# Performance work log

Measured on AMD Instinct MI355X. Metric: run time of the kernel, lower is better.

The kernel has to match this reference:

```python
import math
import jax
import jax.numpy as jnp
from jax import lax
import numpy as np

D_MODEL = 1024
BATCH = 8
SEQ = 4096
DEPTH = 4

CTX_LEN = 256
GRID_W = 64
HEAD_DIM = 64
DN_HEADS = 4
GA_HEADS = 4
GA_KV_HEADS = 2
WA_HEADS = 4
WA_KV_HEADS = 2
FT_GROUPS = 4
FT_GROUP_DIM = 64
D_MIX = (DN_HEADS + GA_HEADS + WA_HEADS) * HEAD_DIM + FT_GROUPS * FT_GROUP_DIM
DN_DIM = DN_HEADS * HEAD_DIM
DN_COLS = 4 * DN_DIM + 4 * DN_HEADS
GA_COLS = (GA_HEADS + 2 * GA_KV_HEADS) * HEAD_DIM
WA_COLS = (WA_HEADS + 2 * WA_KV_HEADS) * HEAD_DIM
FT_COLS = FT_GROUPS * FT_GROUP_DIM
IN_COLS = DN_COLS + GA_COLS + WA_COLS + FT_COLS
CONV_W = 3
DN_CHUNK = 64
Q_BLOCK = 128
WINDOW = 128
ROPE_THETA = 10000.0
FFN_HIDDEN = 256 * math.ceil(8 * D_MODEL / (3 * 256))
N_MOD = 6
EPS = 1e-6
NEG_INF = -1e30


def _split(t, sizes):
    return jnp.split(t, [int(s) for s in np.cumsum(sizes)[:-1]], axis=-1)


def rms_norm(t, gain):
    tf = t.astype(jnp.float32)
    y = tf * lax.rsqrt(jnp.mean(tf * tf, -1, keepdims=True) + EPS)
    return (y * gain.astype(jnp.float32)).astype(t.dtype)


def l2_normalize(t):
    return t * lax.rsqrt(jnp.sum(t * t, -1, keepdims=True) + EPS)


def modulate(h, shift, scale):
    return h * (1 + scale) + shift


def swiglu(h, w_gate, w_up, w_down):
    return (jax.nn.silu(h @ w_gate) * (h @ w_up)) @ w_down


def axial_rope(n_tokens):
    rows = n_tokens // GRID_W
    row = jnp.repeat(jnp.arange(rows, dtype=jnp.float32), GRID_W)
    col = jnp.tile(jnp.arange(GRID_W, dtype=jnp.float32), rows)
    n_freq = HEAD_DIM // 4
    inv_freq = ROPE_THETA ** (-jnp.arange(n_freq, dtype=jnp.float32) / n_freq)
    ang = jnp.concatenate([row[:, None] * inv_freq, col[:, None] * inv_freq], -1)
    return jnp.cos(ang), jnp.sin(ang)


def apply_rope(t, cos, sin):
    tf = t.astype(jnp.float32)
    t1, t2 = tf[..., :HEAD_DIM // 2], tf[..., HEAD_DIM // 2:]
    cs, sn = cos[:, None, :], sin[:, None, :]
    return jnp.concatenate([t1 * cs - t2 * sn, t1 * sn + t2 * cs], -1).astype(t.dtype)


def short_conv(t, w):
    r = CONV_W // 2
    n = t.shape[1]
    tp = jnp.pad(t, ((0, 0), (r, r), (0, 0)))
    out = tp[:, 0:n] * w[0]
    for j in range(1, CONV_W):
        out = out + tp[:, j:j + n] * w[j]
    return out


def deltanet_prep(p, conv_w, A_log, dt_bias):
    B, S, _ = p.shape
    qkv, z, a, b = _split(p, [3 * DN_DIM, DN_DIM, 2 * DN_HEADS, 2 * DN_HEADS])
    qkv = jax.nn.silu(short_conv(qkv, conv_w)).astype(jnp.float32)
    q, k, v = [t.reshape(B, S, DN_HEADS, HEAD_DIM) for t in jnp.split(qkv, 3, -1)]
    q = l2_normalize(q) * HEAD_DIM ** -0.5
    k = l2_normalize(k)
    a = a.astype(jnp.float32).reshape(B, S, 2, DN_HEADS)
    b = b.astype(jnp.float32).reshape(B, S, 2, DN_HEADS)
    g = -jnp.exp(A_log.astype(jnp.float32)) * jax.nn.softplus(a + dt_bias.astype(jnp.float32))
    beta = jax.nn.sigmoid(b)
    return q, k, v, g, beta, z


def gated_delta_chunked(q, k, v, g, beta, state0):
    B, S, H, dk = q.shape
    dv = v.shape[-1]
    C = DN_CHUNK
    N = S // C

    def chunks(t):
        t = t.reshape((B, N, C, H) + t.shape[3:])
        return jnp.moveaxis(t, (1, 3), (0, 2))

    qc, kc, vc, gc, bc = [chunks(t) for t in (q, k, v, g, beta)]
    gcum = jnp.cumsum(gc, -1)
    idx = jnp.arange(C)
    incl = idx[:, None] >= idx[None, :]
    strict = idx[:, None] > idx[None, :]
    decay = jnp.exp(jnp.where(incl, gcum[..., :, None] - gcum[..., None, :], NEG_INF))
    kb = kc * bc[..., None]
    a_mat = jnp.where(strict, jnp.einsum('nbhid,nbhjd->nbhij', kb, kc) * decay, 0.0)
    rhs = jnp.concatenate([vc * bc[..., None], kb * jnp.exp(gcum)[..., None]], -1)
    sol = lax.linalg.triangular_solve(a_mat, rhs, left_side=True, lower=True, unit_diagonal=True)
    u, w = sol[..., :dv], sol[..., dv:]
    intra = jnp.where(incl, jnp.einsum('nbhid,nbhjd->nbhij', qc, kc) * decay, 0.0)
    q_dec = qc * jnp.exp(gcum)[..., None]
    k_dec = kc * jnp.exp(gcum[..., -1:] - gcum)[..., None]
    g_end = jnp.exp(gcum[..., -1])

    def step(state, xs):
        q_i, a_i, u_i, w_i, k_i, ge_i = xs
        v_new = u_i - jnp.einsum('bhcd,bhde->bhce', w_i, state)
        o_i = jnp.einsum('bhcd,bhde->bhce', q_i, state) + jnp.einsum('bhij,bhje->bhie', a_i, v_new)
        state = state * ge_i[..., None, None] + jnp.einsum('bhcd,bhce->bhde', k_i, v_new)
        return state, o_i

    state, o = lax.scan(step, state0, (q_dec, intra, u, w, k_dec, g_end))
    o = jnp.moveaxis(o, (0, 2), (1, 3)).reshape(B, S, H, dv)
    return o, state


def _flip(t, direction):
    return jnp.flip(t, 1) if direction == 1 else t


def gated_head_out(o, z, norm_g):
    B, S = o.shape[:2]
    zh = z.reshape(B, S, DN_HEADS, HEAD_DIM).astype(jnp.float32)
    return (rms_norm(o, norm_g) * jax.nn.silu(zh)).reshape(B, S, DN_DIM).astype(z.dtype)


def deltanet_mixer(p, pc, conv_w, A_log, dt_bias, norm_g, with_ctx):
    q, k, v, g, beta, z = deltanet_prep(p, conv_w, A_log, dt_bias)
    qc, kc, vc, gc, bc, zc = deltanet_prep(pc, conv_w, A_log, dt_bias)
    zero = jnp.zeros((p.shape[0], DN_HEADS, HEAD_DIM, HEAD_DIM), jnp.float32)
    o_lat, o_ctx = [], []
    for d in range(2):
        oc, state = gated_delta_chunked(_flip(qc, d), _flip(kc, d), _flip(vc, d),
                                        _flip(gc[:, :, d], d), _flip(bc[:, :, d], d), zero)
        ol, _ = gated_delta_chunked(_flip(q, d), _flip(k, d), _flip(v, d),
                                    _flip(g[:, :, d], d), _flip(beta[:, :, d], d), state)
        o_lat.append(_flip(ol, d))
        o_ctx.append(_flip(oc, d))
    y = gated_head_out(o_lat[0] + o_lat[1], z, norm_g)
    yc = gated_head_out(o_ctx[0] + o_ctx[1], zc, norm_g) if with_ctx else None
    return y, yc


def attn_heads(p, n_q, n_kv, q_gain, k_gain, rope):
    B, S, _ = p.shape
    q, k, v = _split(p, [n_q * HEAD_DIM, n_kv * HEAD_DIM, n_kv * HEAD_DIM])
    q = rms_norm(q.reshape(B, S, n_q, HEAD_DIM), q_gain)
    k = rms_norm(k.reshape(B, S, n_kv, HEAD_DIM), k_gain)
    v = v.reshape(B, S, n_kv, HEAD_DIM)
    if rope is not None:
        q = apply_rope(q, *rope)
        k = apply_rope(k, *rope)
    return q, k, v


def context_attention(qc, kc, vc, sink=None):
    B, L, Hq, d = qc.shape
    Hkv = kc.shape[2]
    G = Hq // Hkv
    qg = qc.reshape(B, L, Hkv, G, d)
    s = jnp.einsum('bqhgd,bkhd->bhgqk', qg, kc, preferred_element_type=jnp.float32) * d ** -0.5
    if sink is not None:
        sink_col = jnp.broadcast_to(sink.reshape(1, Hkv, G, 1, 1).astype(jnp.float32), s.shape[:-1] + (1,))
        s = jnp.concatenate([s, sink_col], -1)
    p = jax.nn.softmax(s, -1)[..., :L].astype(vc.dtype)
    return jnp.einsum('bhgqk,bkhd->bqhgd', p, vc).reshape(B, L, Hq * d)


def global_attention(q, k, v, kc, vc):
    B, S, Hq, d = q.shape
    Hkv = k.shape[2]
    G = Hq // Hkv
    nb = S // Q_BLOCK
    keys = jnp.concatenate([kc, k], 1)
    vals = jnp.concatenate([vc, v], 1)
    qb = jnp.moveaxis(q.reshape(B, nb, Q_BLOCK, Hkv, G, d), 1, 0)

    def one_block(qi):
        s = jnp.einsum('bqhgd,bkhd->bhgqk', qi, keys, preferred_element_type=jnp.float32) * d ** -0.5
        p = jax.nn.softmax(s, -1).astype(vals.dtype)
        return jnp.einsum('bhgqk,bkhd->bqhgd', p, vals)

    o = lax.map(one_block, qb)
    return jnp.moveaxis(o, 0, 1).reshape(B, S, Hq * d)


def window_attention(q, k, v, kc, vc, sink):
    B, S, Hq, d = q.shape
    Hkv = k.shape[2]
    G = Hq // Hkv
    L = kc.shape[1]
    nb = S // Q_BLOCK
    band = 3 * Q_BLOCK

    def bands(t):
        tp = jnp.pad(t, ((0, 0), (Q_BLOCK, Q_BLOCK), (0, 0), (0, 0))).reshape(B, nb + 2, Q_BLOCK, Hkv, d)
        return jnp.concatenate([tp[:, :-2], tp[:, 1:-1], tp[:, 2:]], axis=2)

    kb, vb = bands(k), bands(v)
    qb = q.reshape(B, nb, Q_BLOCK, Hkv, G, d)
    scale = d ** -0.5
    s_loc = jnp.einsum('bnqhgd,bnkhd->bnhgqk', qb, kb, preferred_element_type=jnp.float32) * scale
    s_ctx = jnp.einsum('bnqhgd,bkhd->bnhgqk', qb, kc, preferred_element_type=jnp.float32) * scale
    qpos = jnp.arange(nb)[:, None] * Q_BLOCK + jnp.arange(Q_BLOCK)[None]
    kpos = jnp.arange(nb)[:, None] * Q_BLOCK - Q_BLOCK + jnp.arange(band)[None]
    valid = ((jnp.abs(qpos[:, :, None] - kpos[:, None, :]) <= WINDOW)
             & (kpos[:, None, :] >= 0) & (kpos[:, None, :] < S))
    s_loc = jnp.where(valid[None, :, None, None], s_loc, NEG_INF)
    sink_col = jnp.broadcast_to(sink.reshape(1, 1, Hkv, G, 1, 1).astype(jnp.float32), s_loc.shape[:-1] + (1,))
    p = jax.nn.softmax(jnp.concatenate([s_loc, s_ctx, sink_col], -1), -1).astype(v.dtype)
    o = (jnp.einsum('bnhgqk,bnkhd->bnqhgd', p[..., :band], vb)
         + jnp.einsum('bnhgqk,bkhd->bnqhgd', p[..., band:band + L], vc))
    return o.reshape(B, S, Hq * d)


def fourier_mix(u):
    B, S, _ = u.shape
    uf = u.astype(jnp.float32).reshape(B, S, FT_GROUPS, FT_GROUP_DIM)
    y = jnp.fft.fft2(uf, axes=(1, 3), norm='ortho').real
    return y.reshape(B, S, FT_COLS).astype(u.dtype)


def hybrid_mixer(p, pc, rope, conv_w, A_log, dt_bias, dn_norm_g, ga_qn, ga_kn, wa_qn, wa_kn, sink, with_ctx):
    p_dn, p_ga, p_wa, p_ft = _split(p, [DN_COLS, GA_COLS, WA_COLS, FT_COLS])
    c_dn, c_ga, c_wa, c_ft = _split(pc, [DN_COLS, GA_COLS, WA_COLS, FT_COLS])
    y_dn, yc_dn = deltanet_mixer(p_dn, c_dn, conv_w, A_log, dt_bias, dn_norm_g, with_ctx)
    q1, k1, v1 = attn_heads(p_ga, GA_HEADS, GA_KV_HEADS, ga_qn, ga_kn, rope)
    qc1, kc1, vc1 = attn_heads(c_ga, GA_HEADS, GA_KV_HEADS, ga_qn, ga_kn, None)
    y_ga = global_attention(q1, k1, v1, kc1, vc1)
    q2, k2, v2 = attn_heads(p_wa, WA_HEADS, WA_KV_HEADS, wa_qn, wa_kn, rope)
    qc2, kc2, vc2 = attn_heads(c_wa, WA_HEADS, WA_KV_HEADS, wa_qn, wa_kn, None)
    y_wa = window_attention(q2, k2, v2, kc2, vc2, sink)
    y_ft = fourier_mix(p_ft)
    y = jnp.concatenate([y_dn, y_ga, y_wa, y_ft], -1)
    if not with_ctx:
        return y, None
    yc = jnp.concatenate([yc_dn, context_attention(qc1, kc1, vc1),
                          context_attention(qc2, kc2, vc2, sink), fourier_mix(c_ft)], -1)
    return y, yc

# ... rest of the reference not shown
```

## Files before the change

### kernel.hip

```cpp
#include <hip/hip_runtime.h>
#include <hip/hip_cooperative_groups.h>
#include <stdint.h>
#include <stdio.h>
namespace cg = cooperative_groups;

typedef unsigned short bf16_t;
typedef short bf16x8 __attribute__((ext_vector_type(8)));
typedef short bf16x4 __attribute__((ext_vector_type(4)));
typedef float f32x4 __attribute__((ext_vector_type(4)));
typedef unsigned u32x4 __attribute__((ext_vector_type(4)));
#define DI __device__ __forceinline__
#define MFMA16(a, b, c) __builtin_amdgcn_mfma_f32_16x16x32_bf16((a), (b), (c), 0, 0, 0)

constexpr int NB = 8, SEQ = 4096, LC = 256, TB = 4352, T = NB * TB, DM = 1024, PW = 2064, HID = 2816, NCH = 68;
constexpr int NIN_PAD = 2560;
constexpr float EPS = 1e-6f;
constexpr float LOG2E = 1.4426950408889634f;

constexpr size_t OFF_MOD = 0;
constexpr size_t OFF_ROPEC = 1u << 20;
constexpr size_t OFF_ROPES = OFF_ROPEC + 524288;
constexpr size_t OFF_CS64 = OFF_ROPES + 524288;
constexpr size_t OFF_ADFTC = OFF_CS64 + 16384;
constexpr size_t OFF_CTR = OFF_ADFTC + 262144;
// ... 221 lines not shown
    const int cur = t & 1;
    if (t + 1 < nt) G8_STAGE(Ab, Bb, cur ^ 1, t + 1);
    G8_COMPUTE(cur);
    WAIT_V(0);
    __syncthreads();
  }
  gemm_epilogue<MODE>(p, l, acc, m0, n0, wr, wc, fr, fq, (const LAS float*)(lds + 131072));
}

struct GTile { int m0, n0, kb, nk, atomic; };
template <int MODE>
DI bool gemm_next_tile(int k, int nM, int nN, int Kit, GTile& g, bool skipctx = false) {
  const int ntl = nM * nN, per = ntl >> 3;
  const int nb8 = gridDim.x >> 3, xcd = blockIdx.x & 7, j = blockIdx.x >> 3;
  const int R = per / nb8, rem = per - R * nb8;
  int loc;
  g.kb = 0; g.nk = Kit; g.atomic = 0;
  if (k < R) loc = k * nb8 + j;
  else if (k == R && rem > 0) {
    int S = 1;
    if (false) { S = nb8 / rem; while (S > 1 && (Kit % S)) --S; }
    if (j >= rem * S) return false;
    loc = R * nb8 + j / S;
    if (S > 1) { g.nk = Kit / S; g.kb = (j % S) * g.nk; g.atomic = 1; }
  } else return false;
  const int L = xcd * per + loc;
  const int nig = 8 * nN, gid = L / nig, fm = gid * 8, gsz = (nM - fm) < 8 ? (nM - fm) : 8;
  int pm = fm + ((L % nig) % gsz);
  if (skipctx) pm += pm / 16 + 1;
  g.m0 = pm * 256;
  g.n0 = ((L % nig) / gsz) * 256;
  return true;
}

template <int MODE>
DI void gemm_phase(const Params& p, int l, const bf16_t* A, int lda, const bf16_t* Bt, int ldb, int K, int nM, int nN, LAS char* lds, bool skipctx = false) {
  G8_SETUP();
  const int Kit = K >> 6;
  GTile cur, nxt;
  bool have = gemm_next_tile<MODE>(0, nM, nN, Kit, cur, skipctx);
  if (have) G8_STAGE(A + (size_t)cur.m0 * lda, Bt + (size_t)cur.n0 * ldb, 0, cur.kb);
  for (int k = 0; have; ++k) {
    const bool hn = gemm_next_tile<MODE>(k + 1, nM, nN, Kit, nxt, skipctx);
    f32x4 acc[8][4];
#pragma unroll
    for (int i = 0; i < 8; ++i)
#pragma unroll
      for (int j = 0; j < 4; ++j) acc[i][j] = f32x4{0.f, 0.f, 0.f, 0.f};
    const bf16_t* Ab = A + (size_t)cur.m0 * lda;
    const bf16_t* Bb = Bt + (size_t)cur.n0 * ldb;
    LAS float* cst = (LAS float*)(lds + 131072 + (k & 1) * 4096);
    if (MODE == EP_P || MODE == EP_GU) {
      const float* rss = (const float*)(p.ws + (MODE == EP_P ? OFF_RSS1 : OFF_RSS2));
      const float* bias = (const float*)(p.ws + (MODE == EP_P ? OFF_BIAS1 : OFF_BIAS2)) + ((size_t)(l * 9 + bidx_of(cur.m0))) * (MODE == EP_P ? 2560 : 5632);
      cst[tid] = tid < 256 ? rss[cur.m0 + tid] : bias[cur.n0 + tid - 256];
    }
    if (MODE == EP_RES1 || MODE == EP_RES2) {
      const float* mrow = modrow(p, l, cur.m0);
      const int c = cur.n0 + (tid & 255);
      if (tid < 256) cst[256 + tid] = mrow[(MODE == EP_RES1 ? 2048 : 5120) + c];
      else {
        const float* ng = (MODE == EP_RES1) ? p.norm2_g + l * 1024 : p.norm1_g + (l < 3 ? l + 1 : 0) * 1024;
        const float* nsc = (MODE == EP_RES1) ? mrow + 4096 : modrow(p, l < 3 ? l + 1 : 0, cur.m0) + 1024;
        cst[256 + tid] = ng[c] * (1.f + nsc[c]);
      }
    }
    WAIT_V(0);
    __syncthreads();
    for (int t = 0; t < cur.nk; ++t) {
      const int cb = t & 1;
      if (t + 1 < cur.nk) G8_STAGE(Ab, Bb, cb ^ 1, cur.kb + t + 1);
      G8_COMPUTE(cb);
      WAIT_V(0);
      __syncthreads();
    }
    if (hn) G8_STAGE(A + (size_t)nxt.m0 * lda, Bt + (size_t)nxt.n0 * ldb, 0, nxt.kb);
    gemm_epilogue<MODE>(p, l, acc, cur.m0, cur.n0, wr, wc, fr, fq, cst);
    cur = nxt;
    have = hn;
  }
}

template <int MODE>
DI void gemm_epilogue8(const Params& p, int l, const f32x4 (&acc)[2][2][4][2], int m0, int n0, int wr, int wc, int fr, int fq, const LAS float* cst) {
#pragma unroll
  for (int ai = 0; ai < 2; ++ai)
#pragma unroll
    for (int mm = 0; mm < 4; ++mm) {
      const int rl = ai * 128 + wr * 64 + mm * 16 + fr;
      const int m = m0 + rl;
      if (MODE == EP_P) {
        bf16_t* Pp = (bf16_t*)(p.ws + OFF_P) + (size_t)m * PW;
        bf16_t* Zp = (bf16_t*)(p.ws + OFF_Z) + (size_t)m * 256;
        const float rs = rsqrtf(cst[rl] * (1.f / 1024.f) + EPS);
#pragma unroll
        for (int bj = 0; bj < 2; ++bj)
#pragma unroll
          for (int nn = 0; nn < 2; ++nn) {
            const int cl = bj * 128 + wc * 32 + nn * 16 + fq * 4, n = n0 + cl;
            const f32x4 bq = *(const LAS f32x4*)(cst + 256 + cl);
            const f32x4& a = acc[ai][bj][mm][nn];
            uint2 v = {pk(a[0] * rs + bq[0], a[1] * rs + bq[1]), pk(a[2] * rs + bq[2], a[3] * rs + bq[3])};
            if (n < 768) *(uint2*)(Pp + n) = v;
            else if (n < 1024) *(uint2*)(Zp + (n - 768)) = v;
            else if (n < 2320) *(uint2*)(Pp + (n - 256)) = v;
          }
      } else if (MODE == EP_RES1 || MODE == EP_RES2) {
        float* xo = xrow(p, m);
        const bool emit = (MODE == EP_RES1) || (l < 3);
        bf16_t* hb = (bf16_t*)(p.ws + OFF_HB) + (size_t)m * 1024;
        float4 xv[4];
#pragma unroll
        for (int q4 = 0; q4 < 4; ++q4) xv[q4] = *(const float4*)(xo + n0 + (q4 >> 1) * 128 + wc * 32 + (q4 & 1) * 16 + fq * 4);
        float ssq = 0.f;
#pragma unroll
        for (int q4 = 0; q4 < 4; ++q4) {
          const int cl = (q4 >> 1) * 128 + wc * 32 + (q4 & 1) * 16 + fq * 4, n = n0 + cl;
          const f32x4 gq = *(const LAS f32x4*)(cst + 256 + cl), mq = *(const LAS f32x4*)(cst + 512 + cl);
          const f32x4& a = acc[ai][q4 >> 1][mm][q4 & 1];
          xv[q4].x += gq[0] * a[0]; xv[q4].y += gq[1] * a[1]; xv[q4].z += gq[2] * a[2]; xv[q4].w += gq[3] * a[3];
          *(float4*)(xo + n) = xv[q4];
          if (emit) {
            ssq += xv[q4].x * xv[q4].x + xv[q4].y * xv[q4].y + xv[q4].z * xv[q4].z + xv[q4].w * xv[q4].w;
            *(uint2*)(hb + n) = uint2{pk(xv[q4].x * mq[0], xv[q4].y * mq[1]), pk(xv[q4].z * mq[2], xv[q4].w * mq[3])};
          }
        }
        if (emit) {
          ssq += __shfl_xor(ssq, 16);
          ssq += __shfl_xor(ssq, 32);
          if (fq == 0) unsafeAtomicAdd((float*)(p.ws + (MODE == EP_RES1 ? OFF_RSS2 : OFF_RSS1)) + m, ssq);
        }
      } else if (MODE == EP_GU) {
        bf16_t* hp = (bf16_t*)(p.ws + OFF_HM) + (size_t)m * HID;
        const float rs = rsqrtf(cst[rl] * (1.f / 1024.f) + EPS);
#pragma unroll
        for (int bj = 0; bj < 2; ++bj) {
          const int cl = bj * 128 + wc * 32 + fq * 4;
          const int hcol = ((n0 + bj * 128 + wc * 32) >> 1) + fq * 4;
          const f32x4 bg = *(const LAS f32x4*)(cst + 256 + cl), bu = *(const LAS f32x4*)(cst + 256 + cl + 16);
          const f32x4& ag = acc[ai][bj][mm][0];
          const f32x4& au = acc[ai][bj][mm][1];
          float o[4];
#pragma unroll
          for (int r = 0; r < 4; ++r) o[r] = silu_f(ag[r] * rs + bg[r]) * (au[r] * rs + bu[r]);
          *(uint2*)(hp + hcol) = uint2{pk(o[0], o[1]), pk(o[2], o[3])};
        }
      } else {
        bf16_t* dp = (bf16_t*)(p.ws + OFF_DN + (size_t)40 * 1024 * 1024) + (size_t)m * 1024;
#pragma unroll
        for (int q4 = 0; q4 < 4; ++q4) {
          const f32x4& a = acc[ai][q4 >> 1][mm][q4 & 1];
          *(uint2*)(dp + n0 + (q4 >> 1) * 128 + wc * 32 + (q4 & 1) * 16 + fq * 4) = uint2{pk(a[0], a[1]), pk(a[2], a[3])};
        }
      }
    }
}

template <int MODE>
DI void gemm_phase8(const Params& p, int l, const bf16_t* A, const bf16_t* Bt, int K, int nM, int nN, LAS char* lds, bool skipctx) {
  constexpr int HT = 128 * 64;
  const int tid = ltid_full(), wid = tid >> 6, lane = tid & 63;
  const int wr = wid >> 2, wc = wid & 3, fr = lane & 15, fq = lane >> 4;
  unsigned soff[2];
#pragma unroll
  for (int i = 0; i < 2; ++i) { int R, C; stage_rc(tid * 16 + i * 8192, R, C); soff[i] = (unsigned)(R * K + C) * 2u; }
#define P8_SA(b, h) (lds + (((b) * 2 + (h)) * HT) * 2)
#define P8_SB(b, h) (lds + ((4 + (b) * 2 + (h)) * HT) * 2)
#define P8_STAGE(P_, BASE_, br_, kt_)                                                                                                          \
  do {                                                                                                                                        \
    const unsigned long long _gi = (unsigned long long)((BASE_) + (size_t)(br_) * K + (size_t)(kt_) * 64);                                       \
    const char* _g = (const char*)(((unsigned long long)(unsigned)__builtin_amdgcn_readfirstlane((int)(_gi >> 32)) << 32) |                    \
                                   (unsigned)__builtin_amdgcn_readfirstlane((int)(unsigned)_gi));     \
    _Pragma("unroll") for (int _i = 0; _i < 2; ++_i)                                                                                          \
      __builtin_amdgcn_global_load_lds((const unsigned*)(_g + soff[_i]), (LAS unsigned*)((P_) + wid * 1024 + _i * 8192), 16, 0, 0);            \
  } while (0)
#define P8_LDA(dst, b, h)                                                                                                                     \
  _Pragma("unroll") for (int m_ = 0; m_ < 4; ++m_) _Pragma("unroll") for (int k_ = 0; k_ < 2; ++k_)                                           \
    dst[m_][k_] = *(const LAS bf16x8*)(P8_SA(b, h) + lds_byte(wr * 64 + m_ * 16 + fr, k_ * 32 + fq * 8))
#define P8_LDB(dst, b, h)                                                                                                                     \
  _Pragma("unroll") for (int n_ = 0; n_ < 2; ++n_) _Pragma("unroll") for (int k_ = 0; k_ < 2; ++k_)                                           \
    dst[n_][k_] = *(const LAS bf16x8*)(P8_SB(b, h) + lds_byte(wc * 32 + n_ * 16 + fr, k_ * 32 + fq * 8))
#define P8_MMA(ai, bj, At_, Bt_)                                                                                                              \
  do {                                                                                                                                        \
    __builtin_amdgcn_s_setprio(1);                                                                                                            \
    _Pragma("unroll") for (int m_ = 0; m_ < 4; ++m_) _Pragma("unroll") for (int n_ = 0; n_ < 2; ++n_) _Pragma("unroll") for (int k_ = 0; k_ < 2; ++k_) \
      acc[ai][bj][m_][n_] = MFMA16(Bt_[n_][k_], At_[m_][k_], acc[ai][bj][m_][n_]);                                                            \
    __builtin_amdgcn_s_setprio(0);                                                                                                            \
  } while (0)
#define P8_MMA_B1(ai, bj, At_, Bt_) do { if (!skipb1) P8_MMA(ai, bj, At_, Bt_); } while (0)
#define P8_WAIT_L(n) asm volatile("s_waitcnt lgkmcnt(%0)" ::"n"(n) : "memory")
#define P8_BAR __builtin_amdgcn_s_barrier()
#define P8_SCHED __builtin_amdgcn_sched_barrier(0)
  const int nt = K >> 6;
  GTile cur;
  for (int k = 0; gemm_next_tile<EP_P>(k, nM, nN, nt, cur, skipctx); ++k) {
    const int brow = cur.m0, bcol = cur.n0;
    const bool skipb1 = (MODE == EP_P) && (bcol + 128 >= 2320);
    LAS float* cst = (LAS float*)(lds + 131072 + (k & 1) * 4096);
    if (MODE == EP_P || MODE == EP_GU) {
      const float* rss = (const float*)(p.ws + (MODE == EP_P ? OFF_RSS1 : OFF_RSS2));
      const float* bias = (const float*)(p.ws + (MODE == EP_P ? OFF_BIAS1 : OFF_BIAS2)) + ((size_t)(l * 9 + bidx_of(brow))) * (MODE == EP_P ? 2560 : 5632);
      cst[tid] = tid < 256 ? rss[brow + tid] : bias[bcol + tid - 256];
    }
    if (MODE == EP_RES1 || MODE == EP_RES2) {
      const float* mrow = modrow(p, l, brow);
      const int c = bcol + (tid & 255);
      if (tid < 256) cst[256 + tid] = mrow[(MODE == EP_RES1 ? 2048 : 5120) + c];
      else {
        const float* ng = (MODE == EP_RES1) ? p.norm2_g + l * 1024 : p.norm1_g + (l < 3 ? l + 1 : 0) * 1024;
        const float* nsc = (MODE == EP_RES1) ? mrow + 4096 : modrow(p, l < 3 ? l + 1 : 0, brow) + 1024;
        cst[256 + tid] = ng[c] * (1.f + nsc[c]);
      }
    }
    f32x4 acc[2][2][4][2];
#pragma unroll
    for (int a_ = 0; a_ < 2; ++a_)
#pragma unroll
      for (int b_ = 0; b_ < 2; ++b_)
#pragma unroll
        for (int m_ = 0; m_ < 4; ++m_)
#pragma unroll
          for (int n_ = 0; n_ < 2; ++n_) acc[a_][b_][m_][n_] = f32x4{0.f, 0.f, 0.f, 0.f};
    bf16x8 At[4][2], B0[2][2], B1[2][2];
    __syncthreads();
    P8_STAGE(P8_SB(0, 0), Bt, bcol, 0); P8_STAGE(P8_SA(0, 0), A, brow, 0);
    P8_STAGE(P8_SB(0, 1), Bt, bcol + 128, 0); P8_STAGE(P8_SA(0, 1), A, brow + 128, 0);
    if (wr == 1) P8_BAR;
    WAIT_V(4); P8_BAR;
    P8_STAGE(P8_SB(1, 0), Bt, bcol, 1); P8_STAGE(P8_SA(1, 0), A, brow, 1); P8_STAGE(P8_SB(1, 1), Bt, bcol + 128, 1);
    WAIT_V(6); P8_BAR;
    for (int t = 0; t < nt - 2; t += 2) {
      P8_LDB(B0, 0, 0); P8_SCHED; P8_LDA(At, 0, 0); P8_STAGE(P8_SA(1, 1), A, brow + 128, t + 1);
      P8_WAIT_L(8); P8_BAR; P8_WAIT_L(0); P8_MMA(0, 0, At, B0); P8_BAR; P8_SCHED;
      P8_LDB(B1, 0, 1); P8_STAGE(P8_SB(0, 0), Bt, bcol, t + 2);
      P8_BAR; P8_WAIT_L(0); P8_MMA_B1(0, 1, At, B1); P8_BAR;
      P8_LDA(At, 0, 1); P8_STAGE(P8_SA(0, 0), A, brow, t + 2);
      P8_BAR; P8_WAIT_L(0); P8_MMA(1, 0, At, B0); P8_BAR; P8_SCHED;
      P8_STAGE(P8_SB(0, 1), Bt, bcol + 128, t + 2);
      WAIT_V(6); P8_BAR; P8_MMA_B1(1, 1, At, B1); P8_BAR;
      P8_LDB(B0, 1, 0); P8_SCHED; P8_LDA(At, 1, 0); P8_STAGE(P8_SA(0, 1), A, brow + 128, t + 2);
      P8_WAIT_L(8); P8_BAR; P8_WAIT_L(0); P8_MMA(0, 0, At, B0); P8_BAR; P8_SCHED;
      P8_LDB(B1, 1, 1); P8_STAGE(P8_SB(1, 0), Bt, bcol, t + 3);
      P8_BAR; P8_WAIT_L(0); P8_MMA_B1(0, 1, At, B1); P8_BAR;
      P8_LDA(At, 1, 1); P8_STAGE(P8_SA(1, 0), A, brow, t + 3);
      P8_BAR; P8_WAIT_L(0); P8_MMA(1, 0, At, B0); P8_BAR; P8_SCHED;
      P8_STAGE(P8_SB(1, 1), Bt, bcol + 128, t + 3);
      WAIT_V(6); P8_BAR; P8_MMA_B1(1, 1, At, B1); P8_BAR;
    }
    { P8_LDB(B0, 0, 0); P8_LDA(At, 0, 0); P8_STAGE(P8_SA(1, 1), A, brow + 128, nt - 1);
      P8_BAR; P8_WAIT_L(0); P8_MMA(0, 0, At, B0); P8_BAR;
      P8_LDB(B1, 0, 1); P8_BAR; P8_WAIT_L(0); P8_MMA_B1(0, 1, At, B1); P8_BAR;
      P8_LDA(At, 0, 1); WAIT_V(4); P8_BAR; P8_WAIT_L(0); P8_MMA(1, 0, At, B0); P8_MMA_B1(1, 1, At, B1); P8_BAR; }
    { P8_LDB(B0, 1, 0); P8_LDA(At, 1, 0); WAIT_V(2); P8_BAR; P8_WAIT_L(0); P8_MMA(0, 0, At, B0); P8_BAR;
      P8_LDB(B1, 1, 1); WAIT_V(0); P8_BAR; P8_WAIT_L(0); P8_MMA_B1(0, 1, At, B1); P8_BAR;
      P8_LDA(At, 1, 1); P8_BAR; P8_WAIT_L(0); P8_MMA(1, 0, At, B0); P8_MMA_B1(1, 1, At, B1); P8_BAR; }
    if (wr == 0) P8_BAR;
    gemm_epilogue8<MODE>(p, l, acc, brow, bcol, wr, wc, fr, fq, cst);
  }
}

template <bool BIAS>
DI void wconv_tile(const float* src0, const float* src1, int N, int K, bf16_t* dst, int kind, int kt, int nt, char* smem, const float* shvec = nullptr, float* bias = nullptr, int npad = 0) {
  float* tile = (float*)smem;
  const int tid = ltid();
  __syncthreads();
  {
    const int nn = tid & 63, kk0 = tid >> 6;
    const int R = nt * 64 + nn;
    const float* src = src0;
    int col = R;
    bool ok = true;
    if (kind == 1) {
      const int grp = R >> 5, up = (R >> 4) & 1;
      col = grp * 16 + (R & 15);
      src = up ? src1 : src0;
    } else ok = R < N;
    float wv[16];
#pragma unroll
    for (int i = 0; i < 16; ++i) wv[i] = ok ? src[(size_t)(kt * 64 + kk0 + i * 4) * N + col] : 0.f;
#pragma unroll
    for (int i = 0; i < 16; ++i) tile[(kk0 + i * 4) * 65 + nn] = wv[i];
    if (BIAS) {
      float* svs = tile + 64 * 65;
      for (int o = tid; o < 9 * 64; o += 256) svs[o] = shvec[(size_t)(o >> 6) * 6144 + kt * 64 + (o & 63)];
    }
  }
  __syncthreads();
  {
    const int rr = tid >> 2, kc = (tid & 3) * 16;
    unsigned o[8];
#pragma unroll
    for (int e = 0; e < 8; ++e) o[e] = pk(tile[(kc + 2 * e) * 65 + rr], tile[(kc + 2 * e + 1) * 65 + rr]);
    bf16_t* d = dst + (size_t)(nt * 64 + rr) * K + kt * 64 + kc;
    *(uint4*)d = uint4{o[0], o[1], o[2], o[3]};
    *(uint4*)(d + 8) = uint4{o[4], o[5], o[6], o[7]};
  }
  if (BIAS) {
    for (int o = tid; o < 9 * 64; o += 256) {
      const int bq = o >> 6, nn = o & 63;
      const float* sv = tile + 64 * 65 + bq * 64;
      float a = 0.f;
#pragma unroll 8
      for (int kk = 0; kk < 64; ++kk) a += sv[kk] * tile[kk * 65 + nn];
      unsafeAtomicAdd(bias + (size_t)bq * npad + nt * 64 + nn, a);
    }
  }
}

DI void mod_item(const Params& p, int item, char* smem) {
  const int l = item / 96, cgp = item % 96;
  float* sc = (float*)smem;
  float* red = sc + 9 * 1024;
  const int tid = ltid();
  __syncthreads();
  for (int i = tid; i < 9 * 1024; i += 256) {
    const int r = i >> 10, k = i & 1023;
    const float v = r < 8 ? p.c[r * 1024 + k] : p.c_ctx[k];
    sc[i] = silu_f(v);
  }
  __syncthreads();
  const int kq = tid >> 6, cc = tid & 63, col = cgp * 64 + cc;
  float acc[9];
#pragma unroll
  for (int r = 0; r < 9; ++r) acc[r] = 0.f;
  const float* wp = p.w_ada + (size_t)l * 1024 * 6144 + col;
#pragma unroll 8
  for (int k = kq * 256; k < kq * 256 + 256; ++k) {
    const float wv = wp[(size_t)k * 6144];
#pragma unroll
    for (int r = 0; r < 9; ++r) acc[r] += sc[r * 1024 + k] * wv;
  }
#pragma unroll
  for (int r = 0; r < 9; ++r) red[(kq * 9 + r) * 64 + cc] = acc[r];
  __syncthreads();
  for (int i = tid; i < 9 * 64; i += 256) {
    const int r = i >> 6, c2 = i & 63;
    const float s = red[(0 * 9 + r) * 64 + c2] + red[(1 * 9 + r) * 64 + c2] + red[(2 * 9 + r) * 64 + c2] + red[(3 * 9 + r) * 64 + c2];
    ((float*)(p.ws + OFF_MOD))[((size_t)(l * 9 + r)) * 6144 + cgp * 64 + c2] = s + p.b_ada[l * 6144 + cgp * 64 + c2];
  }
}
// ... 325 lines not shown
    const float eg = __expf(gc[d * 64 + i]);
    bf16_t* qd = base + 4096 + i * 64;
#pragma unroll
    for (int q4 = 0; q4 < 4; ++q4) {
      const int pos = (cq >> 1) * 32 + q4 * 8 + (cq & 1) * 4;
      *(uint2*)(qd + pos) = uint2{pk(qv[q4 * 4] * eg, qv[q4 * 4 + 1] * eg), pk(qv[q4 * 4 + 2] * eg, qv[q4 * 4 + 3] * eg)};
    }
  }
#pragma unroll
  for (int d = 0; d < 2; ++d) {
    const int cb = ((b * 4 + h) * 2 + d) * NCH + dn_step(c, d);
    bf16_t* kt = (bf16_t*)(p.ws + OFF_DN + (size_t)cb * SZ_CB) + 3 * 4096 + tau * 64 + cq * 16;
    const float gl63 = gc[d * 64 + 63];
    unsigned o[8];
#pragma unroll
    for (int e2 = 0; e2 < 8; ++e2) {
      float vals[2];
#pragma unroll
      for (int hq = 0; hq < 2; ++hq) {
        const int e = e2 * 2 + hq;
        const int i = (2 * (cq >> 1) + ((e >> 2) & 1)) * 16 + ((((cq & 1) << 1) | (e >> 3)) << 2) + (e & 3);
        const int ta = d ? 63 - i : i;
        vals[hq] = kf[ta * 64 + tau] * __expf(gl63 - gc[d * 64 + i]);
      }
      o[e2] = pk(vals[0], vals[1]);
    }
    *(uint4*)kt = uint4{o[0], o[1], o[2], o[3]};
    *(uint4*)(kt + 8) = uint4{o[4], o[5], o[6], o[7]};
  }
  if (tid < 128) {
    const int d = tid >> 6;
    const int cb = ((b * 4 + h) * 2 + d) * NCH + dn_step(c, d);
    ((float*)(p.ws + OFF_GEND))[(size_t)cb * 64 + (tid & 63)] = __expf(gc[d * 64 + 63]);
  }
  f32x4 KK[4], QK[4];
  {
    bf16x8 ak[2], aq[2];
#pragma unroll
    for (int ks = 0; ks < 2; ++ks) {
      ak[ks] = *(const bf16x8*)(kb + (w * 16 + lr) * 72 + ks * 32 + lq * 8);
      aq[ks] = *(const bf16x8*)(qb + (w * 16 + lr) * 72 + ks * 32 + lq * 8);
    }
#pragma unroll
    for (int nt = 0; nt < 4; ++nt) {
      KK[nt] = f32x4{0.f, 0.f, 0.f, 0.f};
      QK[nt] = f32x4{0.f, 0.f, 0.f, 0.f};
#pragma unroll
      for (int ks = 0; ks < 2; ++ks) {
        const bf16x8 bk = *(const bf16x8*)(kb + (nt * 16 + lr) * 72 + ks * 32 + lq * 8);
        KK[nt] = MFMA16(ak[ks], bk, KK[nt]);
        QK[nt] = MFMA16(aq[ks], bk, QK[nt]);
      }
    }
  }
  const int sd = w >> 1, half = w & 1;
  float xs[64];
#pragma unroll
  for (int i = 0; i < 64; ++i) {
    const int ta = sd ? 63 - i : i;
    const float bt = bd[sd * 64 + i];
    xs[i] = half ? kf[ta * 64 + lane] * bt * __expf(gc[sd * 64 + i]) : vf[ta * 64 + lane] * bt;
    if ((i & 7) == 7) asm volatile("" ::: "memory");
  }
  __syncthreads();
#pragma unroll
  for (int d = 0; d < 2; ++d) {
    const int cb = ((b * 4 + h) * 2 + d) * NCH + dn_step(c, d);
    bf16_t* inb = (bf16_t*)(p.ws + OFF_DN + (size_t)cb * SZ_CB) + 2 * 4096;
#pragma unroll
    for (int nt = 0; nt < 4; ++nt)
#pragma unroll
      for (int r = 0; r < 4; ++r) {
        const int ti = w * 16 + lq * 4 + r, tj = nt * 16 + lr;
        const int i = d ? 63 - ti : ti, j = d ? 63 - tj : tj;
        const float dec = (i >= j) ? __expf(gc[d * 64 + i] - gc[d * 64 + j]) : 0.f;
        Am[d * 4096 + i * 64 + j] = (i > j) ? bd[d * 64 + i] * KK[nt][r] * dec : 0.f;
        inb[i * 64 + permk(j)] = f2bf(QK[nt][r] * dec);
        if (r == 3) asm volatile("" ::: "memory");
      }
  }
  __syncthreads();
  {
    const float* Ad = Am + sd * 4096;
#pragma unroll
    for (int i = 1; i < 64; ++i) {
      float s = xs[i];
#pragma unroll
      for (int j4 = 0; j4 <= (i - 1) / 4; ++j4) {
        const float4 a = *(const float4*)(Ad + i * 64 + j4 * 4);
        s -= a.x * xs[j4 * 4];
        s -= a.y * xs[j4 * 4 + 1];
        s -= a.z * xs[j4 * 4 + 2];
        s -= a.w * xs[j4 * 4 + 3];
      }
      xs[i] = s;
      asm volatile("" ::: "memory");
    }
    const int cb = ((b * 4 + h) * 2 + sd) * NCH + dn_step(c, sd);
    bf16_t* base = (bf16_t*)(p.ws + OFF_DN + (size_t)cb * SZ_CB);
    if (half == 0) {
      bf16_t* U = base + 4 * 4096;
#pragma unroll
      for (int i4 = 0; i4 < 16; ++i4) {
        const int mt = i4 >> 2, q4 = i4 & 3;
        *(uint2*)(U + ((((mt * 4 + (lane >> 4)) * 4 + q4) * 16 + (lane & 15)) << 2)) = uint2{pk(xs[i4 * 4], xs[i4 * 4 + 1]), pk(xs[i4 * 4 + 2], xs[i4 * 4 + 3])};
      }
    } else {
      bf16_t* Wn = base;
      const int pc = permk(lane);
#pragma unroll
      for (int i = 0; i < 64; ++i) Wn[i * 64 + pc] = f2bf(-xs[i]);
    }
  }
}

DI bf16x8 pack8(const f32x4& a, const f32x4& b) {
  uint4 u = {pk(a[0], a[1]), pk(a[2], a[3]), pk(b[0], b[1]), pk(b[2], b[3])};
  return __builtin_bit_cast(bf16x8, u);
}

DI void dnscan_item(const Params& p, int item, LAS char* lb) {
  const int b = item >> 3, h = (item >> 1) & 3, d = item & 1;
  int tid_ = ltid();
  const int lane = tid_ & 63, w = tid_ >> 6, lr = lane & 15, lq = lane >> 4;
  f32x4 S[4];
#pragma unroll
  for (int mt = 0; mt < 4; ++mt) S[mt] = f32x4{0.f, 0.f, 0.f, 0.f};
  const int cb0 = ((b * 4 + h) * 2 + d) * NCH;
  unsigned pfacc = 0u;
  int soff[8];
#pragma unroll
  for (int i = 0; i < 8; ++i) {
    const int j = w * 512 + i * 64 + lane, jj = j & 511, row = jj >> 3, ch = jj & 7;
    soff[i] = (j >> 9) * 4096 + row * 64 + ((ch ^ (row & 7)) << 3);
  }
#define SC_STAGE(buf, step)                                                                                                                   \
  do {                                                                                                                                        \
    const bf16_t* gb_ = (const bf16_t*)(p.ws + OFF_DN + (size_t)(cb0 + (step)) * SZ_CB);                                                       \
    _Pragma("unroll") for (int i = 0; i < 8; ++i)                                                                                             \
      __builtin_amdgcn_global_load_lds((const unsigned*)(gb_ + soff[i]), (LAS unsigned*)(lb + (buf) * 32768 + (w * 512 + i * 64) * 16), 16, 0, 0); \
  } while (0)
  int foff[4][2];
#pragma unroll
  for (int mt = 0; mt < 4; ++mt)
#pragma unroll
    for (int ks = 0; ks < 2; ++ks) { const int row = mt * 16 + lr; foff[mt][ks] = row * 128 + (((ks * 4 + lq) ^ (row & 7)) << 4); }
  SC_STAGE(0, 0);
  uint2 uu[4];
  float ge;
  {
    const bf16_t* base = (const bf16_t*)(p.ws + OFF_DN + (size_t)cb0 * SZ_CB);
#pragma unroll
    for (int mt = 0; mt < 4; ++mt) uu[mt] = *(const uint2*)(base + 4 * 4096 + ((((mt * 4 + w) * 4 + lq) * 16 + lr) << 2));
    ge = ((const float*)(p.ws + OFF_GEND))[(size_t)cb0 * 64 + lane];
  }
  WAIT_V(0);
#pragma unroll 1
  for (int s = 0; s < NCH; ++s) {
    WAIT_V(8);
    __syncthreads();
    if (s + 1 < NCH) SC_STAGE((s + 1) & 1, s + 1);
    uint2 un[4] = {uu[0], uu[1], uu[2], uu[3]};
    float gn = ge;
    if (s + 1 < NCH) {
      const bf16_t* nb = (const bf16_t*)(p.ws + OFF_DN + (size_t)(cb0 + s + 1) * SZ_CB);
#pragma unroll
      for (int mt = 0; mt < 4; ++mt) un[mt] = *(const uint2*)(nb + 4 * 4096 + ((((mt * 4 + w) * 4 + lq) * 16 + lr) << 2));
      gn = ((const float*)(p.ws + OFF_GEND))[(size_t)(cb0 + s + 1) * 64 + lane];
    }
    unsigned pf0 = 0u, pf1 = 0u;
    if (s + 2 < NCH) {
      const unsigned* nb = (const unsigned*)(p.ws + OFF_DN + (size_t)(cb0 + s + 2) * SZ_CB);
      pf0 = nb[(w * 80 + lane) * 32];
      if (lane < 16) pf1 = nb[(w * 80 + 64 + lane) * 32];
    }
    const LAS char* sb = lb + (s & 1) * 32768;
    bf16x8 sB[2];
    sB[0] = pack8(S[0], S[1]);
// ... 246 lines not shown
    for (unsigned j = 0; j < 16; ++j) { const unsigned c = xb_ld(&bar[XB_XCNT(j)]); sum += c; cnt += (c > 0u) ? 1u : 0u; mine = (j == x) ? c : mine; }
    if (sum == G) break;
    __builtin_amdgcn_s_sleep(1);
    if ((++sp & 255u) == 0u) { if (xb_ld(&bar[XB_TMO])) break; if (sp > XB_SPIN_CAP) { atomicAdd(&bar[XB_TMO], 1u); break; } }
  }
  nloc = mine > 0u ? mine : 1u; nx = cnt > 0u ? cnt : 1u;
}
DI void xcd_barrier(const XcdBarrier& b) {
  asm volatile("s_waitcnt vmcnt(0)" ::: "memory");
  __syncthreads();
  if (ltid_full() == 0) {
    unsigned* bar = b.bar;
    asm volatile("" : "+s"(bar));
    __builtin_amdgcn_s_waitcnt(0);
    unsigned nloc = b.st[0], nx = b.st[1];
    if (nloc == 0u) { xcd_barrier_complete(bar, b.x, nloc, nx); b.st[0] = nloc; b.st[1] = nx; }
    const unsigned old = xb_add(&bar[XB_XSUB(b.x)], 1u);
    const unsigned gen = old / nloc;
    if (old + 1u == (gen + 1u) * nloc) {
      __builtin_amdgcn_fence(__ATOMIC_RELEASE, "agent");
      asm volatile("s_waitcnt vmcnt(0)" ::: "memory");
      const unsigned og = xb_add(&bar[XB_TOP], 1u);
      const unsigned tg = og / nx;
      if (og + 1u == (tg + 1u) * nx) xb_add(&bar[XB_TOPGEN], 1u);
      else XB_SPIN(xb_ld(&bar[XB_TOPGEN]) == tg, bar);
      __builtin_amdgcn_fence(__ATOMIC_ACQUIRE, "agent");
      xb_add(&bar[XB_XGEN(b.x)], 1u);
      asm volatile("s_waitcnt vmcnt(0)" ::: "memory");
    } else {
      XB_SPIN(xb_ld(&bar[XB_XGEN(b.x)]) == gen, bar);
      __builtin_amdgcn_fence(__ATOMIC_ACQUIRE, "agent");
      asm volatile("s_waitcnt vmcnt(0)" ::: "memory");
    }
  }
  __syncthreads();
}


DI Params load_params(const volatile LAS unsigned* sp) {
  Params q;
  unsigned long long* dst = (unsigned long long*)&q;
#pragma unroll
  for (int i = 0; i < (int)(sizeof(Params) / 8); ++i) {
    const unsigned lo = (unsigned)__builtin_amdgcn_readfirstlane((int)sp[2 * i]), hi = (unsigned)__builtin_amdgcn_readfirstlane((int)sp[2 * i + 1]);
    dst[i] = ((unsigned long long)hi << 32) | lo;
  }
  return q;
}
#define GSYNC() do { XcdBarrier xb_; xb_.bar = (unsigned*)(q.ws + OFF_BAR); xb_.x = xb_xcc_id(); xb_.st = (volatile LAS unsigned*)&xb_words; xcd_barrier(xb_); } while (0)
__global__ void __launch_bounds__(512, 2) mega(Params p) {
  extern __shared__ __attribute__((aligned(1024))) char dsm[];
  __shared__ uint4 xb_words;
  __shared__ int s_item;
  cg::grid_group grid = cg::this_grid();
  __shared__ unsigned sparams[sizeof(Params) / 4];
  if (threadIdx.x == 0) xb_words = make_uint4(0u, 0u, 0u, 0u);
  if (threadIdx.x < sizeof(Params) / 4) sparams[threadIdx.x] = ((const unsigned*)&p)[threadIdx.x];
  __syncthreads();
  (void)xcd_barrier_post((unsigned*)(p.ws + OFF_BAR), (volatile LAS unsigned*)&xb_words);
  const int nblk = gridDim.x, bid = blockIdx.x;
  LAS char* lds = (LAS char*)dsm;
  phase0(p, dsm);
#if EXP == 6
  __syncthreads();
  phase0(p, dsm);
#endif
  grid.sync();
  for (int l = 0; l < 4; ++l) {
    Params q = load_params((const volatile LAS unsigned*)sparams);
#define RELAUNDER() q = load_params((const volatile LAS unsigned*)sparams)
#define Hb ((const bf16_t*)(q.ws + OFF_HB))
    RELAUNDER();
    if (l == 0) {
      { const int hf = ltid_full() >> 8; char* smem = dsm + hf * HALF_SMEM; (void)smem;
      for (int pi = bid; pi < (T / 4 + 16 * 40) / 2; pi += nblk) {
        const int it = pi * 2 + hf;
        if (it < T / 4) norm_item(q, it);
        else { const int j = it - T / 4; wconv_tile<true>(q.w_in, nullptr, 2320, 1024, (bf16_t*)(q.ws + OFF_WIN), 0, j % 16, j / 16, smem, (const float*)(q.ws + OFF_MOD), (float*)(q.ws + OFF_BIAS1), 2560); }
      }
      }
      GSYNC();
    }
    RELAUNDER();
    gemm_phase8<EP_P>(q, l, Hb, (const bf16_t*)(q.ws + OFF_WIN), 1024, 136, 10, lds, false);
#if EXP == 1
    gemm_phase<EP_P>(q, l, Hb, 1024, (const bf16_t*)(q.ws + OFF_WIN), 1024, 1024, 136, 10, lds);
#endif
    GSYNC();
    RELAUNDER();
    { const int hf = ltid_full() >> 8; char* smem = dsm + hf * HALF_SMEM; (void)smem;
#if EXP == 3
    for (int rep = 0; rep < 2; ++rep)
#endif
    for (int pi = bid; pi < (NB * 4 * NCH + NB * NCH) / 2; pi += nblk) {
      const int it = pi * 2 + hf;
      if (it < NB * 4 * NCH) dnprep_item(q, l, it, smem, dsm);
      else aprep_item(q, l, it - NB * 4 * NCH, smem);
    }
    }
    GSYNC();
    RELAUNDER();
    {
    {
#if EXP == 2
      for (int rep = 0; rep < 2; ++rep) {
      int* ctr = (int*)(q.ws + OFF_CTR) + l + rep * 8;
#else
      {
      int* ctr = (int*)(q.ws + OFF_CTR) + l;
#endif
      constexpr int N_SCAN = 32, N_FT = 128, N_FTC = 8, N_GA = 512, N_WA = 512, N_CTXA = 64;
      constexpr int N_WO = 16 * 16 / 2, N_GU = 16 * 88 / 2, N_WD = 44 * 16 / 2, N_WI = 16 * 40 / 2;
      const int n_ctxa = l < 3 ? N_CTXA : 0;
      const int TOT = N_SCAN + N_FT + N_FTC + N_GA + N_WA + n_ctxa + N_WO + N_GU + N_WD + (l < 3 ? N_WI : 0);
      while (true) {
        __syncthreads();
        if (ltid_full() == 0) s_item = atomicAdd(ctr, 1);
        __syncthreads();
        int it = s_item;
        if (it >= TOT) break;
        const int hf = ltid_full() >> 8; char* smem = dsm + hf * HALF_SMEM;
        if (it < N_SCAN) { dnscan_item(q, it * 2 + hf, lds + hf * 65536); continue; }
        it -= N_SCAN;
        if (it < N_FT) { gemm8<EP_FT>(q, l, (const bf16_t*)(q.ws + OFF_ADFT), 4160, (const bf16_t*)(q.ws + OFF_BTFT), 4160, 4160, (it >> 3) * 256, (it & 7) * 256, lds); continue; }
        it -= N_FT;
        if (it < N_FTC) { gemm8<EP_FTC>(q, l, (const bf16_t*)(q.ws + OFF_ADFTC), 512, (const bf16_t*)(q.ws + OFF_BTFTC), 512, 512, 0, it * 256, lds); continue; }
        it -= N_FTC;
        if (it < N_GA) { const int j = it * 2 + hf; attn_item(q, l, 0, j >> 7, (j >> 6) & 1, 4 + (j & 63), smem); continue; }
        it -= N_GA;
        if (it < N_WA) { const int j = it * 2 + hf; attn_item(q, l, 1, j >> 7, (j >> 6) & 1, 4 + (j & 63), smem); continue; }
        it -= N_WA;
        if (it < n_ctxa) { const int j = it * 2 + hf; const int type = j >> 6, r = j & 63; attn_item(q, l, type, r >> 3, (r >> 2) & 1, r & 3, smem); continue; }
        it -= n_ctxa;
        {
          int j = it * 2 + hf;
          if (j < 2 * N_WO) { wconv_tile<false>(q.w_out + (size_t)l * 1024 * 1024, nullptr, 1024, 1024, (bf16_t*)(q.ws + OFF_WOUT), 0, j % 16, j / 16, smem); continue; }
          j -= 2 * N_WO;
          if (j < 2 * N_GU) { wconv_tile<true>(q.w_gate + (size_t)l * 1024 * HID, q.w_up + (size_t)l * 1024 * HID, HID, 1024, (bf16_t*)(q.ws + OFF_WGU), 1, j % 16, j / 16, smem,
                                     (const float*)(q.ws + OFF_MOD) + (size_t)l * 9 * 6144 + 3072, (float*)(q.ws + OFF_BIAS2) + (size_t)l * 9 * 5632, 5632); continue; }
          j -= 2 * N_GU;
          if (j < 2 * N_WD) { wconv_tile<false>(q.w_down + (size_t)l * HID * 1024, nullptr, 1024, HID, (bf16_t*)(q.ws + OFF_WD), 0, j % 44, j / 44, smem); continue; }
          j -= 2 * N_WD;
          wconv_tile<true>(q.w_in + (size_t)(l + 1) * 1024 * 2320, nullptr, 2320, 1024, (bf16_t*)(q.ws + OFF_WIN), 0, j % 16, j / 16, smem,
                           (const float*)(q.ws + OFF_MOD) + (size_t)(l + 1) * 9 * 6144, (float*)(q.ws + OFF_BIAS1) + (size_t)(l + 1) * 9 * 2560, 2560);
        }
      }
      }
    }
    }
    GSYNC();
    RELAUNDER();
    { const int hf = ltid_full() >> 8; char* smem = dsm + hf * HALF_SMEM; (void)smem;
    {
      for (int pi = bid; pi < T / 8; pi += nblk) dnmerge_item(q, l, pi * 2 + hf);
    }
    }
    GSYNC();
    RELAUNDER();
#if EXP == 1
    gemm_phase<EP_DUMMY>(q, l, (const bf16_t*)(q.ws + OFF_YMIX), 1024, (const bf16_t*)(q.ws + OFF_WOUT), 1024, 1024, 136, 4, lds);
#endif
    gemm_phase8<EP_RES1>(q, l, (const bf16_t*)(q.ws + OFF_YMIX), (const bf16_t*)(q.ws + OFF_WOUT), 1024, l == 3 ? 128 : 136, 4, lds, l == 3);
    GSYNC();
    RELAUNDER();
    gemm_phase8<EP_GU>(q, l, Hb, (const bf16_t*)(q.ws + OFF_WGU), 1024, l == 3 ? 128 : 136, 22, lds, l == 3);
#if EXP == 1
    gemm_phase<EP_GU>(q, l, Hb, 1024, (const bf16_t*)(q.ws + OFF_WGU), 1024, 1024, l == 3 ? 128 : 136, 22, lds, l == 3);
#endif
    GSYNC();
    RELAUNDER();
#if EXP == 1
    gemm_phase<EP_DUMMY>(q, l, (const bf16_t*)(q.ws + OFF_HM), HID, (const bf16_t*)(q.ws + OFF_WD), HID, HID, 136, 4, lds);
#endif
    gemm_phase8<EP_RES2>(q, l, (const bf16_t*)(q.ws + OFF_HM), (const bf16_t*)(q.ws + OFF_WD), HID, l == 3 ? 128 : 136, 4, lds, l == 3);
    GSYNC();
  }
}

#undef Hb
extern "C" void kernel_launch(void* const* d_in, const int* in_sizes, int n_in, void* d_out, int out_size, void* d_ws, size_t ws_size,
                              hipStream_t stream) {
  if (ws_size < WS_NEED) { fprintf(stderr, "workspace too small: %zu < %zu\n", ws_size, (size_t)WS_NEED); return; }
  static int grid_blocks = 0;
  if (!grid_blocks) {
    int dev = 0, cus = 0, per_cu = 0;
    (void)hipGetDevice(&dev);
    (void)hipDeviceGetAttribute(&cus, hipDeviceAttributeMultiprocessorCount, dev);
    if (hipFuncSetAttribute((const void*)mega, hipFuncAttributeMaxDynamicSharedMemorySize, LDS_BYTES) != hipSuccess) fprintf(stderr, "hipFuncSetAttribute failed\n");
    (void)hipOccupancyMaxActiveBlocksPerMultiprocessor(&per_cu, mega, 512, LDS_BYTES);
    if (per_cu < 1) { fprintf(stderr, "occupancy query returned %d\n", per_cu); per_cu = 1; }
    grid_blocks = (cus / 8) * 8;
  }
  Params p{};
  const float** pf = (const float**)&p;
  for (int i = 0; i < 22; ++i) pf[i] = (const float*)d_in[i];
  p.out = (float*)d_out;
  p.ws = (char*)d_ws;
  (void)hipMemsetAsync((char*)d_ws + OFF_BAR, 0, XCD_BAR_WORDS * 4, stream);
  void* args[] = {&p};
  hipError_t e = hipLaunchCooperativeKernel((void*)mega, dim3(grid_blocks), dim3(512), args, LDS_BYTES, stream);
  if (e != hipSuccess) fprintf(stderr, "cooperative launch failed: %s (grid %d)\n", hipGetErrorString(e), grid_blocks);
}
```

Measured before the change: 7.291 ms.

## Schedule context rows as half-height GEMM tiles and prefetch triangular solve rows

Adds a ctxmode-2 tile scheduler to the 256x256 GEMM phases. Latent rows are tiled as before, and the context rows (the 256-row prefix per batch) are handed out as 128-row half tiles in a final round to otherwise idle blocks, skipping the second A half's MFMAs and epilogue. This aims to shrink the tail of the persistent GEMM loop for the input, output and down projections. Separately, the forward-substitution loop in the DeltaNet prep now prefetches the next row of the triangular matrix into registers, which raises register pressure.

```diff
diff --git a/kernel.hip b/kernel.hip
--- a/kernel.hip
+++ b/kernel.hip
@@ -327,11 +327,12 @@
 }
 
 template <int MODE>
-DI void gemm_epilogue8(const Params& p, int l, const f32x4 (&acc)[2][2][4][2], int m0, int n0, int wr, int wc, int fr, int fq, const LAS float* cst) {
+DI void gemm_epilogue8(const Params& p, int l, const f32x4 (&acc)[2][2][4][2], int m0, int n0, int wr, int wc, int fr, int fq, const LAS float* cst, bool half) {
 #pragma unroll
   for (int ai = 0; ai < 2; ++ai)
 #pragma unroll
     for (int mm = 0; mm < 4; ++mm) {
+      if (ai == 1 && half) continue;
       const int rl = ai * 128 + wr * 64 + mm * 16 + fr;
       const int m = m0 + rl;
       if (MODE == EP_P) {
@@ -401,8 +402,22 @@
     }
 }
 
+DI bool next_tile8(int k, int nM, int nN, int Kit, GTile& g, int ctxmode) {
+  if (ctxmode != 2) return gemm_next_tile<EP_P>(k, nM, nN, Kit, g, ctxmode == 1);
+  if (gemm_next_tile<EP_P>(k, 128, nN, Kit, g, true)) return true;
+  const int nb8 = gridDim.x >> 3, per = 16 * nN, R = per / nb8, kx = R + ((per - R * nb8) > 0 ? 1 : 0);
+  const int j = blockIdx.x >> 3;
+  if (k != kx || j >= 2 * nN) return false;
+  const int u = (blockIdx.x & 7) * (2 * nN) + j;
+  g.m0 = (blockIdx.x & 7) * 17 * 256 + ((j / nN) & 1) * 128;
+  g.n0 = (j % nN) * 256;
+  g.kb = 0; g.nk = Kit; g.atomic = 1;
+  (void)u;
+  return true;
+}
+
 template <int MODE>
-DI void gemm_phase8(const Params& p, int l, const bf16_t* A, const bf16_t* Bt, int K, int nM, int nN, LAS char* lds, bool skipctx) {
+DI void gemm_phase8(const Params& p, int l, const bf16_t* A, const bf16_t* Bt, int K, int nM, int nN, LAS char* lds, int ctxmode) {
   constexpr int HT = 128 * 64;
   const int tid = ltid_full(), wid = tid >> 6, lane = tid & 63;
   const int wr = wid >> 2, wc = wid & 3, fr = lane & 15, fq = lane >> 4;
@@ -432,14 +447,16 @@
       acc[ai][bj][m_][n_] = MFMA16(Bt_[n_][k_], At_[m_][k_], acc[ai][bj][m_][n_]);                                                            \
     __builtin_amdgcn_s_setprio(0);                                                                                                            \
   } while (0)
-#define P8_MMA_B1(ai, bj, At_, Bt_) do { if (!skipb1) P8_MMA(ai, bj, At_, Bt_); } while (0)
+#define P8_MMA_B1(ai, bj, At_, Bt_) do { if (!skipb1 && !((ai) == 1 && half)) P8_MMA(ai, bj, At_, Bt_); } while (0)
+#define P8_MMA_A1(ai, bj, At_, Bt_) do { if (!half) P8_MMA(ai, bj, At_, Bt_); } while (0)
 #define P8_WAIT_L(n) asm volatile("s_waitcnt lgkmcnt(%0)" ::"n"(n) : "memory")
 #define P8_BAR __builtin_amdgcn_s_barrier()
 #define P8_SCHED __builtin_amdgcn_sched_barrier(0)
   const int nt = K >> 6;
   GTile cur;
-  for (int k = 0; gemm_next_tile<EP_P>(k, nM, nN, nt, cur, skipctx); ++k) {
+  for (int k = 0; next_tile8(k, nM, nN, nt, cur, ctxmode); ++k) {
     const int brow = cur.m0, bcol = cur.n0;
+    const bool half = cur.atomic != 0;
     const bool skipb1 = (MODE == EP_P) && (bcol + 128 >= 2320);
     LAS float* cst = (LAS float*)(lds + 131072 + (k & 1) * 4096);
     if (MODE == EP_P || MODE == EP_GU) {
@@ -480,7 +497,7 @@
       P8_LDB(B1, 0, 1); P8_STAGE(P8_SB(0, 0), Bt, bcol, t + 2);
       P8_BAR; P8_WAIT_L(0); P8_MMA_B1(0, 1, At, B1); P8_BAR;
       P8_LDA(At, 0, 1); P8_STAGE(P8_SA(0, 0), A, brow, t + 2);
-      P8_BAR; P8_WAIT_L(0); P8_MMA(1, 0, At, B0); P8_BAR; P8_SCHED;
+      P8_BAR; P8_WAIT_L(0); P8_MMA_A1(1, 0, At, B0); P8_BAR; P8_SCHED;
       P8_STAGE(P8_SB(0, 1), Bt, bcol + 128, t + 2);
       WAIT_V(6); P8_BAR; P8_MMA_B1(1, 1, At, B1); P8_BAR;
       P8_LDB(B0, 1, 0); P8_SCHED; P8_LDA(At, 1, 0); P8_STAGE(P8_SA(0, 1), A, brow + 128, t + 2);
@@ -488,19 +505,19 @@
       P8_LDB(B1, 1, 1); P8_STAGE(P8_SB(1, 0), Bt, bcol, t + 3);
       P8_BAR; P8_WAIT_L(0); P8_MMA_B1(0, 1, At, B1); P8_BAR;
       P8_LDA(At, 1, 1); P8_STAGE(P8_SA(1, 0), A, brow, t + 3);
-      P8_BAR; P8_WAIT_L(0); P8_MMA(1, 0, At, B0); P8_BAR; P8_SCHED;
+      P8_BAR; P8_WAIT_L(0); P8_MMA_A1(1, 0, At, B0); P8_BAR; P8_SCHED;
       P8_STAGE(P8_SB(1, 1), Bt, bcol + 128, t + 3);
       WAIT_V(6); P8_BAR; P8_MMA_B1(1, 1, At, B1); P8_BAR;
     }
     { P8_LDB(B0, 0, 0); P8_LDA(At, 0, 0); P8_STAGE(P8_SA(1, 1), A, brow + 128, nt - 1);
       P8_BAR; P8_WAIT_L(0); P8_MMA(0, 0, At, B0); P8_BAR;
       P8_LDB(B1, 0, 1); P8_BAR; P8_WAIT_L(0); P8_MMA_B1(0, 1, At, B1); P8_BAR;
-      P8_LDA(At, 0, 1); WAIT_V(4); P8_BAR; P8_WAIT_L(0); P8_MMA(1, 0, At, B0); P8_MMA_B1(1, 1, At, B1); P8_BAR; }
+      P8_LDA(At, 0, 1); WAIT_V(4); P8_BAR; P8_WAIT_L(0); P8_MMA_A1(1, 0, At, B0); P8_MMA_B1(1, 1, At, B1); P8_BAR; }
     { P8_LDB(B0, 1, 0); P8_LDA(At, 1, 0); WAIT_V(2); P8_BAR; P8_WAIT_L(0); P8_MMA(0, 0, At, B0); P8_BAR;
       P8_LDB(B1, 1, 1); WAIT_V(0); P8_BAR; P8_WAIT_L(0); P8_MMA_B1(0, 1, At, B1); P8_BAR;
-      P8_LDA(At, 1, 1); P8_BAR; P8_WAIT_L(0); P8_MMA(1, 0, At, B0); P8_MMA_B1(1, 1, At, B1); P8_BAR; }
+      P8_LDA(At, 1, 1); P8_BAR; P8_WAIT_L(0); P8_MMA_A1(1, 0, At, B0); P8_MMA_B1(1, 1, At, B1); P8_BAR; }
     if (wr == 0) P8_BAR;
-    gemm_epilogue8<MODE>(p, l, acc, brow, bcol, wr, wc, fr, fq, cst);
+    gemm_epilogue8<MODE>(p, l, acc, brow, bcol, wr, wc, fr, fq, cst, half);
   }
 }
 
@@ -992,18 +1009,26 @@
   __syncthreads();
   {
     const float* Ad = Am + sd * 4096;
+    f32x4 an[16];
+    an[0] = *(const f32x4*)(Ad + 1 * 64);
 #pragma unroll
     for (int i = 1; i < 64; ++i) {
-      float s = xs[i];
+      f32x4 ac[16];
+#pragma unroll
+      for (int j4 = 0; j4 <= (i - 1) / 4; ++j4) ac[j4] = an[j4];
+      if (i + 1 < 64) {
+#pragma unroll
+        for (int j4 = 0; j4 <= i / 4; ++j4) an[j4] = *(const f32x4*)(Ad + (i + 1) * 64 + j4 * 4);
+      }
+      float sacc = xs[i];
 #pragma unroll
       for (int j4 = 0; j4 <= (i - 1) / 4; ++j4) {
-        const float4 a = *(const float4*)(Ad + i * 64 + j4 * 4);
-        s -= a.x * xs[j4 * 4];
-        s -= a.y * xs[j4 * 4 + 1];
-        s -= a.z * xs[j4 * 4 + 2];
-        s -= a.w * xs[j4 * 4 + 3];
-      }
-      xs[i] = s;
+        sacc -= ac[j4][0] * xs[j4 * 4];
+        sacc -= ac[j4][1] * xs[j4 * 4 + 1];
+        sacc -= ac[j4][2] * xs[j4 * 4 + 2];
+        sacc -= ac[j4][3] * xs[j4 * 4 + 3];
+      }
+      xs[i] = sacc;
       asm volatile("" ::: "memory");
     }
     const int cb = ((b * 4 + h) * 2 + sd) * NCH + dn_step(c, sd);
@@ -1416,7 +1441,7 @@
       GSYNC();
     }
     RELAUNDER();
-    gemm_phase8<EP_P>(q, l, Hb, (const bf16_t*)(q.ws + OFF_WIN), 1024, 136, 10, lds, false);
+    gemm_phase8<EP_P>(q, l, Hb, (const bf16_t*)(q.ws + OFF_WIN), 1024, 136, 10, lds, 2);
 #if EXP == 1
     gemm_phase<EP_P>(q, l, Hb, 1024, (const bf16_t*)(q.ws + OFF_WIN), 1024, 1024, 136, 10, lds);
 #endif
@@ -1494,10 +1519,10 @@
 #if EXP == 1
     gemm_phase<EP_DUMMY>(q, l, (const bf16_t*)(q.ws + OFF_YMIX), 1024, (const bf16_t*)(q.ws + OFF_WOUT), 1024, 1024, 136, 4, lds);
 #endif
-    gemm_phase8<EP_RES1>(q, l, (const bf16_t*)(q.ws + OFF_YMIX), (const bf16_t*)(q.ws + OFF_WOUT), 1024, l == 3 ? 128 : 136, 4, lds, l == 3);
+    gemm_phase8<EP_RES1>(q, l, (const bf16_t*)(q.ws + OFF_YMIX), (const bf16_t*)(q.ws + OFF_WOUT), 1024, l == 3 ? 128 : 136, 4, lds, l == 3 ? 1 : 2);
     GSYNC();
     RELAUNDER();
-    gemm_phase8<EP_GU>(q, l, Hb, (const bf16_t*)(q.ws + OFF_WGU), 1024, l == 3 ? 128 : 136, 22, lds, l == 3);
+    gemm_phase8<EP_GU>(q, l, Hb, (const bf16_t*)(q.ws + OFF_WGU), 1024, l == 3 ? 128 : 136, 22, lds, l == 3 ? 1 : 0);
 #if EXP == 1
     gemm_phase<EP_GU>(q, l, Hb, 1024, (const bf16_t*)(q.ws + OFF_WGU), 1024, 1024, l == 3 ? 128 : 136, 22, lds, l == 3);
 #endif
@@ -1506,7 +1531,7 @@
 #if EXP == 1
     gemm_phase<EP_DUMMY>(q, l, (const bf16_t*)(q.ws + OFF_HM), HID, (const bf16_t*)(q.ws + OFF_WD), HID, HID, 136, 4, lds);
 #endif
-    gemm_phase8<EP_RES2>(q, l, (const bf16_t*)(q.ws + OFF_HM), (const bf16_t*)(q.ws + OFF_WD), HID, l == 3 ? 128 : 136, 4, lds, l == 3);
+    gemm_phase8<EP_RES2>(q, l, (const bf16_t*)(q.ws + OFF_HM), (const bf16_t*)(q.ws + OFF_WD), HID, l == 3 ? 128 : 136, 4, lds, l == 3 ? 1 : 2);
     GSYNC();
   }
 }
```

Measured after the change: 7.193 ms. No clear change (-1.3%).
